# Kernel tuning notes

Hardware: AMD Instinct MI355X
Metric: run time of the kernel (lower is better)

Reference implementation:

```python
import math
import jax, jax.numpy as jnp
from jax import lax

D_MODEL = 1024
BATCH = 2
SEQ = 8192
DEPTH = 2

CHUNK = 64
D_FF = 2816
MIX_W = 256
N_BRANCH = 4
S5_GROUPS = 16
S5_GROUP_CH = MIX_W // S5_GROUPS
S5_STATE = 64
POOL_WINDOWS = (2, 4, 8, 16)
POOL_GROUP_CH = MIX_W // len(POOL_WINDOWS)
RW_HEAD = 64
RW_HEADS = MIX_W // RW_HEAD
RW_W_RANK = 64
RW_A_RANK = 64
RW_G_RANK = 128
RW_GN_EPS = 64e-5
CONV_W = 3
NORM_EPS = 1e-6
SPLIT_POINTS = tuple(MIX_W * i for i in range(1, 9))
IN_WIDTH = 8 * MIX_W + N_BRANCH * D_MODEL


def rmsnorm(x, g):
    x32 = x.astype(jnp.float32)
    y = x32 * lax.rsqrt(jnp.mean(x32 * x32, axis=-1, keepdims=True) + NORM_EPS)
    return (y * g.astype(jnp.float32)).astype(x.dtype)


def swiglu(h, w_gate, w_up, w_down):
    return (jax.nn.silu(h @ w_gate) * (h @ w_up)) @ w_down


def shift1(z):
    return jnp.pad(z, ((0, 0), (1, 0), (0, 0)))[:, :-1]


def cmul(ar, ai, br, bi):
    return ar * br - ai * bi, ar * bi + ai * br


def _linrec_combine(e1, e2):
    a1r, a1i, b1r, b1i = e1
    a2r, a2i, b2r, b2i = e2
    ar, ai = cmul(a2r, a2i, a1r, a1i)
    br, bi = cmul(a2r, a2i, b1r, b1i)
    return ar, ai, br + b2r, bi + b2i


def s5_mixer(u, lam_re, lam_im, log_dt, b_re, b_im, c_re, c_im, d, w_glu):
    f32 = jnp.float32
    bsz, s, _ = u.shape
    n_chunk = s // CHUNK
    u32 = u.astype(f32).reshape(bsz, n_chunk, CHUNK, S5_GROUPS, S5_GROUP_CH)
    lr = lam_re.astype(f32)
    li = lam_im.astype(f32)
    dt = jnp.exp(log_dt.astype(f32))[:, None]
    mag = jnp.exp(lr * dt)
    abar_re, abar_im = mag * jnp.cos(li * dt), mag * jnp.sin(li * dt)
    inv = 1.0 / (lr * lr + li * li)
    coef_re, coef_im = cmul(abar_re - 1.0, abar_im, lr * inv, -li * inv)
    bb_re, bb_im = cmul(coef_re[..., None], coef_im[..., None],
                        b_re.astype(f32), b_im.astype(f32))
    bu_re = jnp.einsum('bncgh,gph->bncgp', u32, bb_re)
    bu_im = jnp.einsum('bncgh,gph->bncgp', u32, bb_im)
    a_re = jnp.broadcast_to(abar_re, bu_re.shape)
    a_im = jnp.broadcast_to(abar_im, bu_im.shape)
    pw_re, pw_im, hl_re, hl_im = lax.associative_scan(
        _linrec_combine, (a_re, a_im, bu_re, bu_im), axis=2)
    _, _, he_re, he_im = lax.associative_scan(
        _linrec_combine,
        (pw_re[:, :, -1], pw_im[:, :, -1], hl_re[:, :, -1], hl_im[:, :, -1]), axis=1)
    pad = ((0, 0), (1, 0), (0, 0), (0, 0))
    prev_re = jnp.pad(he_re, pad)[:, :-1][:, :, None]
    prev_im = jnp.pad(he_im, pad)[:, :-1][:, :, None]
    cr, ci = cmul(pw_re, pw_im, prev_re, prev_im)
    h_re, h_im = hl_re + cr, hl_im + ci
    y = (jnp.einsum('bncgp,ghp->bncgh', h_re, c_re.astype(f32))
         - jnp.einsum('bncgp,ghp->bncgh', h_im, c_im.astype(f32)))
    y = y.reshape(bsz, s, MIX_W) + d.astype(f32) * u32.reshape(bsz, s, MIX_W)
    g = jax.nn.gelu(y)
    out = g * jax.nn.sigmoid(g @ w_glu.astype(f32))
    return out.astype(u.dtype)


def pool_mixer(u, w, scale):
    f32 = jnp.float32
    bsz, s, _ = u.shape
    u32 = u.astype(f32)
    cs = jnp.cumsum(u32, axis=1)
    t = jnp.arange(1, s + 1, dtype=f32)[None, :, None]
    outs = []
    for gi, win in enumerate(POOL_WINDOWS):
        sl = slice(gi * POOL_GROUP_CH, (gi + 1) * POOL_GROUP_CH)
        c = cs[..., sl]
        lagged = jnp.pad(c, ((0, 0), (win, 0), (0, 0)))[:, :s]
        mean = (c - lagged) / jnp.minimum(t, float(win))
        outs.append(mean - u32[..., sl])
    pooled = jnp.stack(outs, axis=2)
    y = jnp.einsum('bsgc,gcd->bsgd', pooled, w.astype(f32)).reshape(bsz, s, MIX_W)
    return (y * scale.astype(f32)).astype(u.dtype)


def rwkv7_mixer(h, r_p, k_p, v_p, mu_rkv, mu_wag, w0, w1, w2, a0, a1, a2,
                g1, g2, k_k, k_a, r_k, ln_w, ln_b):
    f32 = jnp.float32
    bsz, s, _ = r_p.shape
    r = r_p + (shift1(r_p) - r_p) * mu_rkv[0]
    k = k_p + (shift1(k_p) - k_p) * mu_rkv[1]
    v = v_p + (shift1(v_p) - v_p) * mu_rkv[2]
    hx = shift1(h) - h
    xw = h + hx * mu_wag[0]
    xa = h + hx * mu_wag[1]
    xg = h + hx * mu_wag[2]
    w_log = -jax.nn.softplus(-(w0 + jnp.tanh(xw @ w1) @ w2)) - 0.5
    decay = jnp.exp(-jnp.exp(w_log.astype(f32)))
    a = jax.nn.sigmoid((a0 + (xa @ a1) @ a2).astype(f32))
    g = jax.nn.sigmoid(xg @ g1) @ g2
    k32 = k.astype(f32)
    kk = (k32 * k_k.astype(f32)).reshape(bsz, s, RW_HEADS, RW_HEAD)
    kk = kk / jnp.maximum(jnp.sqrt(jnp.sum(kk * kk, -1, keepdims=True)), 1e-12)
    k32 = k32 * (1.0 + (a - 1.0) * k_a.astype(f32))

    def heads(z):
        return z.astype(f32).reshape(bsz, s, RW_HEADS, RW_HEAD)

    rh, kh, vh = heads(r), heads(k32), heads(v)
    kka = kk * heads(a)
    tm = lambda z: jnp.transpose(z, (1, 0, 2, 3))
    xs = (tm(rh), tm(heads(decay)), tm(kh), tm(vh), tm(kk), tm(kka))

    def step(state, inp):
        r_t, w_t, k_t, v_t, kk_t, b_t = inp
        sa = jnp.einsum('bhvk,bhk->bhv', state, -kk_t)
        state = (state * w_t[:, :, None, :] + sa[..., None] * b_t[:, :, None, :]
                 + v_t[..., None] * k_t[:, :, None, :])
        return state, jnp.einsum('bhvk,bhk->bhv', state, r_t)

    state0 = jnp.zeros((bsz, RW_HEADS, RW_HEAD, RW_HEAD), f32)
    _, o = lax.scan(step, state0, xs)
    o = jnp.transpose(o, (1, 0, 2, 3))
    mu = jnp.mean(o, -1, keepdims=True)
    var = jnp.mean(jnp.square(o - mu), -1, keepdims=True)
    o = ((o - mu) * lax.rsqrt(var + RW_GN_EPS)).reshape(bsz, s, MIX_W)
    o = o * ln_w.astype(f32) + ln_b.astype(f32)
    bonus = jnp.sum(rh * kh * r_k.astype(f32), -1, keepdims=True) * vh
    out = (o + bonus.reshape(bsz, s, MIX_W)) * g.astype(f32)
    return out.astype(h.dtype)


def short_conv_mixer(z_in, b_g, c_g, conv_w):
    z = c_g * z_in
    y = lax.conv_general_dilated(
        z, conv_w.astype(z.dtype)[:, None, :], window_strides=(1,),
        padding=((CONV_W - 1, 0),), dimension_numbers=('NWC', 'WIO', 'NWC'),
        feature_group_count=MIX_W)
    return b_g * y


def setup_inputs(seed: int = 0) -> dict:
    key = jax.random.key(seed)
    ks = iter(jax.random.split(key, 48))
    f32 = jnp.float32
    L, D, F = DEPTH, D_MODEL, D_FF
    G, P, H = S5_GROUPS, S5_STATE, S5_GROUP_CH

    def nrm(shape, scale):
        return jax.random.normal(next(ks), shape, f32) * scale

    def gain(shape):
        return 1.0 + nrm(shape, 0.02)

    def unif(shape, lo, hi):
        return jax.random.uniform(next(ks), shape, f32, lo, hi)

    inp = {}
    inp['x'] = nrm((BATCH, SEQ, D), 1.0)
    inp['ffn1_norm'] = gain((L, D))
    inp['ffn1_w_gate'] = nrm((L, D, F), D ** -0.5)
    inp['ffn1_w_up'] = nrm((L, D, F), D ** -0.5)
    inp['ffn1_w_down'] = nrm((L, F, D), F ** -0.5)
    inp['mix_norm'] = gain((L, D))
    inp['w_in'] = nrm((L, D, IN_WIDTH), D ** -0.5)
    inp['s5_lambda_re'] = -0.5 + nrm((L, G, P), 0.01)
    inp['s5_lambda_im'] = math.pi * jnp.arange(P, dtype=f32)[None, None, :] + nrm((L, G, P), 0.01)
    inp['s5_log_dt'] = unif((L, G), math.log(1e-3), math.log(1e-1))
    inp['s5_b_re'] = nrm((L, G, P, H), (2.0 * H) ** -0.5)
    inp['s5_b_im'] = nrm((L, G, P, H), (2.0 * H) ** -0.5)
    inp['s5_c_re'] = nrm((L, G, H, P), P ** -0.5)
    inp['s5_c_im'] = nrm((L, G, H, P), P ** -0.5)
    inp['s5_d'] = nrm((L, MIX_W), 1.0)
    inp['s5_w_glu'] = nrm((L, MIX_W, MIX_W), MIX_W ** -0.5)
    inp['pool_w'] = nrm((L, len(POOL_WINDOWS), POOL_GROUP_CH, POOL_GROUP_CH), POOL_GROUP_CH ** -0.5)
    inp['pool_scale'] = 1.0 + nrm((L, MIX_W), 0.1)
    inp['rwkv_mu_rkv'] = unif((L, 3, MIX_W), 0.0, 1.0)
    inp['rwkv_mu_wag'] = unif((L, 3, D), 0.0, 1.0)
    inp['rwkv_w0'] = jnp.linspace(-6.5, -1.5, MIX_W, dtype=f32)[None, :] + nrm((L, MIX_W), 0.1)
    inp['rwkv_w1'] = nrm((L, D, RW_W_RANK), D ** -0.5)
    inp['rwkv_w2'] = nrm((L, RW_W_RANK, MIX_W), 0.1 * RW_W_RANK ** -0.5)
    inp['rwkv_a0'] = nrm((L, MIX_W), 0.1)
    inp['rwkv_a1'] = nrm((L, D, RW_A_RANK), D ** -0.5)
    inp['rwkv_a2'] = nrm((L, RW_A_RANK, MIX_W), 0.5 * RW_A_RANK ** -0.5)
    inp['rwkv_g1'] = nrm((L, D, RW_G_RANK), D ** -0.5)
    inp['rwkv_g2'] = nrm((L, RW_G_RANK, MIX_W), RW_G_RANK ** -0.5)
    inp['rwkv_k_k'] = 0.85 + nrm((L, MIX_W), 0.02)
    inp['rwkv_k_a'] = gain((L, MIX_W))
    inp['rwkv_r_k'] = nrm((L, RW_HEADS, RW_HEAD), 0.1)
    inp['rwkv_ln_w'] = gain((L, MIX_W))
    inp['rwkv_ln_b'] = nrm((L, MIX_W), 0.02)
    inp['conv_w'] = nrm((L, CONV_W, MIX_W), CONV_W ** -0.5)
    inp['w_branch'] = nrm((L, N_BRANCH, MIX_W, D), MIX_W ** -0.5)
    inp['w_out'] = nrm((L, D, D), D ** -0.5)
    inp['ffn2_norm'] = gain((L, D))
    inp['ffn2_w_gate'] = nrm((L, D, F), D ** -0.5)
    inp['ffn2_w_up'] = nrm((L, D, F), D ** -0.5)
    inp['ffn2_w_down'] = nrm((L, F, D), F ** -0.5)
    inp['final_norm'] = gain((D,))
    return inp


def reference(x, ffn1_norm, ffn1_w_gate, ffn1_w_up, ffn1_w_down, mix_norm, w_in,
              s5_lambda_re, s5_lambda_im, s5_log_dt, s5_b_re, s5_b_im, s5_c_re, s5_c_im,
              s5_d, s5_w_glu, pool_w, pool_scale, rwkv_mu_rkv, rwkv_mu_wag, rwkv_w0,
              rwkv_w1, rwkv_w2, rwkv_a0, rwkv_a1, rwkv_a2, rwkv_g1, rwkv_g2, rwkv_k_k,
              rwkv_k_a, rwkv_r_k, rwkv_ln_w, rwkv_ln_b, conv_w, w_branch, w_out,
              ffn2_norm, ffn2_w_gate, ffn2_w_up, ffn2_w_down, final_norm):
    bsz, s, _ = x.shape
    for l in range(DEPTH):
        x = x + 0.5 * swiglu(rmsnorm(x, ffn1_norm[l]), ffn1_w_gate[l], ffn1_w_up[l], ffn1_w_down[l])
        h = rmsnorm(x, mix_norm[l])
        p = h @ w_in[l]
        u_a, u_b, r_p, k_p, v_p, z_in, b_g, c_g, gate_pre = jnp.split(p, SPLIT_POINTS, axis=-1)
        y_a = s5_mixer(u_a, s5_lambda_re[l], s5_lambda_im[l], s5_log_dt[l], s5_b_re[l],
                       s5_b_im[l], s5_c_re[l], s5_c_im[l], s5_d[l], s5_w_glu[l])
        y_b = pool_mixer(u_b, pool_w[l], pool_scale[l])
        y_c = rwkv7_mixer(h, r_p, k_p, v_p, rwkv_mu_rkv[l], rwkv_mu_wag[l], rwkv_w0[l],
                          rwkv_w1[l], rwkv_w2[l], rwkv_a0[l], rwkv_a1[l], rwkv_a2[l],
                          rwkv_g1[l], rwkv_g2[l], rwkv_k_k[l], rwkv_k_a[l], rwkv_r_k[l],
                          rwkv_ln_w[l], rwkv_ln_b[l])
        y_d = short_conv_mixer(z_in, b_g, c_g, conv_w[l])
        ys = jnp.stack([y_a, y_b, y_c, y_d], axis=2)
        branches = jnp.einsum('bsgc,gcd->bsgd', ys, w_branch[l])
# ... rest of the reference not shown
```

## Files before the change

### kernel.hip

```cpp
#include <hip/hip_runtime.h>
#include <hip/hip_cooperative_groups.h>
#include <cstdio>
#include <cstdint>
#include <cstddef>
namespace cg = cooperative_groups;
namespace pg8 {
#define PG8_LAS __attribute__((address_space(3)))
typedef unsigned short bf16_t;
typedef short bf16x8 __attribute__((ext_vector_type(8)));
typedef float f32x4 __attribute__((ext_vector_type(4)));
typedef unsigned u32x4 __attribute__((ext_vector_type(4)));
constexpr int BM = 256, BK = 64, HALF = 128, HTB = HALF * BK * 2  , STAGE_BYTES = 8 * HTB, NXCD = 8, WGM = 8;

__host__ __device__ __forceinline__ int lds_byte(int r, int c) { const int st = (r >> 4) * 2 + (c >> 5), rr = r & 15, cc = c & 31, ob = rr * 64 + cc * 2; return st * 1024 + (ob ^ (((ob >> 9) & 1) << 5)); }
__host__ __device__ __forceinline__ void stage_rc(int b, int& R, int& C) { const int st = b / 1024, sb = b % 1024, swz = sb ^ (((sb >> 9) & 1) << 5); R = (st >> 1) * 16 + swz / 64; C = (st & 1) * 32 + (swz % 64) / 2; }
__host__ __device__ __forceinline__ int perm32(int rho) { const int n = rho >> 4, i = rho & 15; return 8 * (i >> 2) + 4 * n + (i & 3); }

struct Unit { int pm, pn, g; };
struct Gemm { const bf16_t* A; const bf16_t* Bt; int M, N, K, nseg; };

struct StaticOrder {
    int nM, nN, nwg, G, c;
    __host__ __device__ void init(int M, int N, int G_, int c_) { nM = M / BM; nN = N / BM; nwg = nM * nN; G = G_; c = c_; }
    __host__ __device__ bool next(int i, Unit& u) const {
// ... 310 lines not shown

__device__ __forceinline__ unsigned f2bf(float f) { unsigned u = __builtin_bit_cast(unsigned, f); return (u + 0x7fffu + ((u >> 16) & 1u)) >> 16; }
__device__ __forceinline__ unsigned pk2(float lo, float hi) { return f2bf(lo) | (f2bf(hi) << 16); }
#define LDS_WAIT() asm volatile("s_waitcnt lgkmcnt(0)" ::: "memory")
template <int CTRL> __device__ __forceinline__ float dppx(float x) { return __builtin_bit_cast(float, __builtin_amdgcn_update_dpp(0, __builtin_bit_cast(int, x), CTRL, 0xf, 0xf, true)); }
__device__ __forceinline__ float allreduce16(float x) { x += dppx<0xB1>(x); x += dppx<0x4E>(x); x += dppx<0x141>(x); x += dppx<0x140>(x); return x; }
__device__ __forceinline__ float wave_sum(float x) { x = allreduce16(x); x += __shfl_xor(x, 16); x += __shfl_xor(x, 32); return x; }
__device__ __forceinline__ float sigmoidf_(float x) { return 1.0f / (1.0f + __expf(-x)); }

__device__ __forceinline__ int tr_rowmap(int mode, int j, int row0) {
    if (mode == 0) return row0 + j;
    if (mode == 1) return 8 * (j >> 2) + (j & 3);
    if (mode == 2) return 8 * (j >> 2) + 4 + (j & 3);
    const int g = j >> 10, d = j & 1023;
    const int pn = 4 * (d >> 8) + 2 * ((d >> 7) & 1) + ((d >> 4) & 1);
    return 256 * pn + 128 * (g >> 1) + 32 * ((d >> 5) & 3) + 16 * (g & 1) + 4 * ((d >> 2) & 3) + (d & 3);
}
__device__ __forceinline__ void tr_item(const float* W, int ldw, int K, int N, bf16_t* WT, int mode, int row0, const float* s1, const float* s2, int smode, LAS float* scr, int item, int lane) {
    const int nblk = N / 32, kb = item / nblk, nb = item % nblk, k0 = 64 * kb, n0 = 32 * nb;
#pragma unroll 8
    for (int i = 0; i < 32; ++i) { const int kk = 2 * i + (lane >> 5); const int k = k0 + kk; float sc = 1.0f;
        if (s1) sc = s1[k];
        if (smode == 1) sc *= s2[k]; else if (smode == 2) sc *= (1.0f - s2[k]);
        scr[kk * 33 + (lane & 31)] = W[(size_t)k * ldw + n0 + (lane & 31)] * sc; }
    LDS_WAIT(); asm volatile("" ::: "memory");
    const int c = lane & 7;
#pragma unroll
    for (int j = 0; j < 4; ++j) { const int n = (lane >> 3) + 8 * j; const LAS float* s = scr + (8 * c) * 33 + n;
        u32x4 o; o.x = pk2(s[0 * 33], s[1 * 33]); o.y = pk2(s[2 * 33], s[3 * 33]); o.z = pk2(s[4 * 33], s[5 * 33]); o.w = pk2(s[6 * 33], s[7 * 33]);
        *(u32x4*)(WT + (size_t)tr_rowmap(mode, n0 + n, row0) * K + k0 + 8 * c) = o; }
    LDS_WAIT(); asm volatile("" ::: "memory");
}
#define TRJ(W_, ldw_, K_, N_, dst_, mode_, row0_, s1_, s2_, smode_) { const int ni_ = ((K_) / 64) * ((N_) / 32); if (r >= 0 && r < ni_) tr_item(W_, ldw_, K_, N_, dst_, mode_, row0_, s1_, s2_, smode_, scr, r, F.lane); r -= ni_; }
__device__ __forceinline__ void conv_first_half(Frame& F, int l) {
    LAS float* scr = (LAS float*)(F.lds + F.wave * 16384);
    const int gw = F.bx * NWAVES + F.wave, NGW = F.G * NWAVES;
    unsigned char* wb = F.ws + WS_W;
    const float* n1 = F.in[1] + (size_t)l * DM; const float* nm = F.in[5] + (size_t)l * DM; const float* mu = F.in[19] + (size_t)l * 3 * DM;
    const float* w1 = F.in[21] + (size_t)l * DM * 64; const float* a1 = F.in[24] + (size_t)l * DM * 64; const float* g1 = F.in[26] + (size_t)l * DM * 128;
    bf16_t* ina = (bf16_t*)(wb + W_INA);
    for (int it = gw;; it += NGW) { int r = it;
        TRJ(F.in[2] + (size_t)l * DM * FF, FF, DM, FF, (bf16_t*)(wb + W_GU1), 1, 0, n1, nullptr, 0)
        TRJ(F.in[3] + (size_t)l * DM * FF, FF, DM, FF, (bf16_t*)(wb + W_GU1), 2, 0, n1, nullptr, 0)
        TRJ(F.in[4] + (size_t)l * FF * DM, DM, FF, DM, (bf16_t*)(wb + W_D1), 0, 0, nullptr, nullptr, 0)
        TRJ(F.in[6] + (size_t)l * DM * INW, INW, DM, 2048, ina, 0, 0, nm, nullptr, 0)
        TRJ(w1, 64, DM, 64, ina, 0, 2048, nm, mu, 2)
        TRJ(a1, 64, DM, 64, ina, 0, 2112, nm, mu + DM, 2)
        TRJ(g1, 128, DM, 128, ina, 0, 2176, nm, mu + 2 * DM, 2)
        TRJ(w1, 64, DM, 64, ina, 0, 2304, nm, mu, 1)
        TRJ(a1, 64, DM, 64, ina, 0, 2368, nm, mu + DM, 1)
        TRJ(g1, 128, DM, 128, ina, 0, 2432, nm, mu + 2 * DM, 1)
        if (r >= 0) break; }
}
__device__ __forceinline__ void conv_second_half(Frame& F, int l) {
    LAS float* scr = (LAS float*)(F.lds + F.wave * 16384);
    const int gw = F.bx * NWAVES + F.wave, NGW = F.G * NWAVES;
    unsigned char* wb = F.ws + WS_W;
    const float* nm = F.in[5] + (size_t)l * DM; const float* n2 = F.in[36] + (size_t)l * DM;
    for (int it = gw;; it += NGW) { int r = it;
        TRJ(F.in[6] + (size_t)l * DM * INW + 2048, INW, DM, 4096, (bf16_t*)(wb + W_ING), 3, 0, nm, nullptr, 0)
        TRJ(F.in[34] + (size_t)l * DM * DM, DM, DM, DM, (bf16_t*)(wb + W_BR), 0, 0, nullptr, nullptr, 0)
        TRJ(F.in[35] + (size_t)l * DM * DM, DM, DM, DM, (bf16_t*)(wb + W_O), 0, 0, nullptr, nullptr, 0)
        TRJ(F.in[37] + (size_t)l * DM * FF, FF, DM, FF, (bf16_t*)(wb + W_GU2), 1, 0, n2, nullptr, 0)
        TRJ(F.in[38] + (size_t)l * DM * FF, FF, DM, FF, (bf16_t*)(wb + W_GU2), 2, 0, n2, nullptr, 0)
        TRJ(F.in[39] + (size_t)l * FF * DM, DM, FF, DM, (bf16_t*)(wb + W_D2), 0, 0, nullptr, nullptr, 0)
        TRJ(F.in[15] + (size_t)l * 256 * 256, 256, 256, 256, (bf16_t*)(wb + W_GLU), 0, 0, nullptr, nullptr, 0)
        if (r >= 0) break; }
}
__device__ __forceinline__ void prep_x(Frame& F) {
    const int gw = F.bx * NWAVES + F.wave, NGW = F.G * NWAVES;
    const float* x = F.in[0];
    for (int m = gw; m < TT; m += NGW) {
        const f32x4* xr = (const f32x4*)(x + (size_t)m * DM) + F.lane; float s = 0.f;
        unsigned long long* o8 = (unsigned long long*)(F.B1 + (size_t)m * DM) + F.lane;
#pragma unroll
        for (int j = 0; j < 4; ++j) { const f32x4 v = xr[64 * j]; s += (v[0] * v[0] + v[1] * v[1]) + (v[2] * v[2] + v[3] * v[3]);
            o8[64 * j] = (unsigned long long)pk2(v[0], v[1]) | ((unsigned long long)pk2(v[2], v[3]) << 32); }
        s += __shfl_xor(s, 1); s += __shfl_xor(s, 2);
        if ((F.lane & 3) == 0) F.SS[(size_t)m * 16 + (F.lane >> 2)] = s;
    }
}
__device__ __forceinline__ void final_norm(Frame& F) {
    const int gw = F.bx * NWAVES + F.wave, NGW = F.G * NWAVES;
    const f32x4* gn = (const f32x4*)F.in[40] + F.lane;
    for (int m = gw; m < TT; m += NGW) {
        const float rs = pg8::row_rstd(F.SS, m);
        f32x4* xr = (f32x4*)(F.X + (size_t)m * DM) + F.lane;
#pragma unroll
        for (int j = 0; j < 4; ++j) { const f32x4 v = xr[64 * j]; xr[64 * j] = v * rs * gn[64 * j]; }
    }
}

struct S5Par { float ar, ai; float bbr[16], bbi[16]; };
__device__ __forceinline__ void s5_params(Frame& F, int l, int g, int p, S5Par& P) {
    asm volatile("" : "+v"(p));
    const float lr = F.in[7][((size_t)l * 16 + g) * 64 + p], li = F.in[8][((size_t)l * 16 + g) * 64 + p], dt = expf(F.in[9][l * 16 + g]);
    const float mag = expf(lr * dt); P.ar = mag * cosf(li * dt); P.ai = mag * sinf(li * dt);
    const float inv = 1.0f / (lr * lr + li * li); const float qr = lr * inv, qi = -li * inv;
    const float cr = (P.ar - 1.0f) * qr - P.ai * qi, ci = (P.ar - 1.0f) * qi + P.ai * qr;
    const f32x4* br = (const f32x4*)(F.in[10] + (((size_t)l * 16 + g) * 64 + p) * 16); const f32x4* bi = (const f32x4*)(F.in[11] + (((size_t)l * 16 + g) * 64 + p) * 16);
#pragma unroll
    for (int q = 0; q < 4; ++q) { const f32x4 a = br[q], b = bi[q];
#pragma unroll
        for (int i = 0; i < 4; ++i) { P.bbr[4 * q + i] = cr * a[i] - ci * b[i]; P.bbi[4 * q + i] = cr * b[i] + ci * a[i]; } }
}
__device__ __forceinline__ void s5_step(const S5Par& P, const LAS float* urow, float& hr, float& hi) {
    const LAS f32x4* u4 = (const LAS f32x4*)urow; float bur = 0.f, bui = 0.f;
#pragma unroll
    for (int q = 0; q < 4; ++q) { const f32x4 u = u4[q];
#pragma unroll
        for (int i = 0; i < 4; ++i) { bur += P.bbr[4 * q + i] * u[i]; bui += P.bbi[4 * q + i] * u[i]; } }
    const float nr = P.ar * hr - P.ai * hi + bur, ni = P.ar * hi + P.ai * hr + bui; hr = nr; hi = ni;
}
__device__ __forceinline__ void load_u5_tile(Frame& F, int t0, LAS float* ubuf) {
    for (int i = F.tid; i < 64 * 64; i += NTHR) { const int t = i >> 6, q = i & 63; const h16x4 v = *(const h16x4*)(F.U5 + (size_t)(t0 + t) * 256 + 4 * q);
        f32x4 f; f[0] = (float)v[0]; f[1] = (float)v[1]; f[2] = (float)v[2]; f[3] = (float)v[3]; *(LAS f32x4*)(ubuf + t * 256 + 4 * q) = f; }
}


template <bool FIRST> __device__ __forceinline__ void mv32(LAS float* accp, float init, const LAS float* hb, const float* wsrc, int ldw) {
    float w[32];
    asm volatile("" : "+v"(wsrc));
#pragma unroll
    for (int j = 0; j < 32; ++j) w[j] = wsrc[(size_t)j * ldw];
#pragma unroll 2
    for (int tt = 0; tt < 32; ++tt) { const LAS f32x4* h4 = (const LAS f32x4*)(hb + tt * 256); float a = FIRST ? init : accp[tt * 256];
#pragma unroll
        for (int q = 0; q < 8; ++q) { const f32x4 v = h4[q]; a += v[0] * w[4 * q] + v[1] * w[4 * q + 1] + v[2] * w[4 * q + 2] + v[3] * w[4 * q + 3]; }
        accp[tt * 256] = a; }
}
__device__ __forceinline__ void m1_phase(Frame& F, int l) {
    conv_second_half(F, l);
    __syncthreads();
    LAS float* ubuf = (LAS float*)F.lds;
    LAS float* pl = (LAS float*)(F.lds + 65536);
    const int tid = F.tid, lane = F.lane, wave = F.wave;
    const int ch = tid & 255, half = tid >> 8;
    for (int c = F.bx; c < TT / 64; c += F.G) {
        const int t0 = c * 64, tb = t0 + half * 32, sb = tb & (SEQ - 1);
        load_u5_tile(F, t0, ubuf);
        {
            const int grp = ch >> 6, win = 2 << grp;
            const h16* up = F.PP + (size_t)tb * 1792 + ch;
            float s = 0.f;
            for (int j = 1; j <= win; ++j) if (sb - j >= 0) s += (float)up[-(ptrdiff_t)j * 1792];
            for (int tt = 0; tt < 32; ++tt) { const float u = (float)up[(size_t)tt * 1792]; s += u; const int pos = sb + tt;
                if (pos - win >= 0) s -= (float)up[(ptrdiff_t)(tt - win) * 1792];
                const float cnt = (float)((pos + 1 < win) ? (pos + 1) : win);
                pl[(half * 32 + tt) * 256 + ch] = s / cnt - u; }
        }
        {
            const h16* zp = F.PP + (size_t)tb * 1792 + 1024 + ch;
            const float cw0 = F.in[33][((size_t)l * 3 + 0) * 256 + ch], cw1 = F.in[33][((size_t)l * 3 + 1) * 256 + ch], cw2 = F.in[33][((size_t)l * 3 + 2) * 256 + ch];
            float z2 = 0.f, z1 = 0.f;
            if (sb >= 1) z1 = (float)zp[-(ptrdiff_t)1792 + 512] * (float)zp[-(ptrdiff_t)1792];
            if (sb >= 2) z2 = (float)zp[-(ptrdiff_t)2 * 1792 + 512] * (float)zp[-(ptrdiff_t)2 * 1792];
            for (int tt = 0; tt < 32; ++tt) { const h16* q = zp + (size_t)tt * 1792; const float z0 = (float)q[512] * (float)q[0];
                const float y = (float)q[256] * (cw0 * z2 + cw1 * z1 + cw2 * z0);
                F.B2[(size_t)(tb + tt) * 1024 + 768 + ch] = (bf16_t)f2bf(y); z2 = z1; z1 = z0; }
        }
        __syncthreads();
#pragma unroll 1
        for (int gi = 0; gi < 2; ++gi) { const int g = wave + 8 * gi; S5Par P; s5_params(F, l, g, lane, P); float hr = 0.f, hi = 0.f;
#pragma unroll 2
            for (int j = 0; j < 64; ++j) s5_step(P, ubuf + j * 256 + g * 16, hr, hi);
            *(f32x2*)(F.E + (((size_t)c * 16 + g) * 64 + lane) * 2) = (f32x2){hr, hi}; }
        __syncthreads();
        LAS float* accu = ubuf + half * 32 * 256 + ch;
        LAS float* accp = pl + half * 32 * 256 + ch;
        {
            const int grp = ch >> 6, d = ch & 63;
            const float* pw = F.in[16] + (((size_t)l * 4 + grp) * 64) * 64 + d;
            mv32<true>(accu, 0.f, pl + half * 32 * 256 + grp * 64, pw, 64);
            mv32<false>(accu, 0.f, pl + half * 32 * 256 + grp * 64 + 32, pw + 32 * 64, 64);
            const float sc = F.in[17][(size_t)l * 256 + ch];
#pragma unroll 4
            for (int tt = 0; tt < 32; ++tt) F.B2[(size_t)(tb + tt) * 1024 + 256 + ch] = (bf16_t)f2bf(accu[tt * 256] * sc);
        }
        __syncthreads();
#pragma unroll 4
        for (int tt = 0; tt < 32; ++tt) { const int t = tb + tt; float pre = (float)F.L16[(size_t)t * 512 + ch];
            if (sb + tt > 0) pre += (float)F.L16[(size_t)(t - 1) * 512 + 256 + ch];
            float a = pre; if (ch < 64) a = tanhf(pre); else if (ch >= 128) a = sigmoidf_(pre);
            ubuf[(half * 32 + tt) * 256 + ch] = a; }
        __syncthreads();
        const int hb = (t0 / SEQ) * 4 + (ch >> 6);
        unsigned char* rwb = F.RW + ((size_t)hb * SEQ + sb) * 896;
        const int cl = ch & 63;
        const LAS float* hrow = ubuf + half * 32 * 256;
        {
            const float* wp = F.in[22] + (size_t)l * 64 * 256 + ch;
            mv32<true>(accp, F.in[20][(size_t)l * 256 + ch], hrow, wp, 256);
            mv32<false>(accp, 0.f, hrow + 32, wp + 32 * 256, 256);
#pragma unroll 2
            for (int tt = 0; tt < 32; ++tt) { const float z = -accp[tt * 256]; const float sp = fmaxf(z, 0.f) + log1pf(expf(-fabsf(z)));
                const float wlog = -sp - 0.5f; const float dec = expf(-expf(wlog));
                *(float*)(rwb + (size_t)tt * 896 + cl * 4) = dec; }
        }
        {
            const float* gp = F.in[27] + (size_t)l * 128 * 256 + ch;
            mv32<true>(accp, 0.f, hrow + 128, gp, 256);
#pragma unroll 1
            for (int kc = 1; kc < 4; ++kc) mv32<false>(accp, 0.f, hrow + 128 + kc * 32, gp + (size_t)kc * 32 * 256, 256);
#pragma unroll 4
            for (int tt = 0; tt < 32; ++tt) F.G16[(size_t)(tb + tt) * 256 + ch] = (h16)accp[tt * 256];
        }
        {
            const float* ap = F.in[25] + (size_t)l * 64 * 256 + ch;
            mv32<true>(accp, F.in[23][(size_t)l * 256 + ch], hrow + 64, ap, 256);
            mv32<false>(accp, 0.f, hrow + 96, ap + 32 * 256, 256);
            const float mur = F.in[18][((size_t)l * 3 + 0) * 256 + ch], muk = F.in[18][((size_t)l * 3 + 1) * 256 + ch], muv = F.in[18][((size_t)l * 3 + 2) * 256 + ch];
            const float kkw = F.in[28][(size_t)l * 256 + ch], kaw = F.in[29][(size_t)l * 256 + ch];
            const h16* pp = F.PP + (size_t)tb * 1792 + 256 + ch;
            float rprev = 0.f, kprev = 0.f, vprev = 0.f;
            if (sb > 0) { rprev = (float)pp[-(ptrdiff_t)1792]; kprev = (float)pp[-(ptrdiff_t)1792 + 256]; vprev = (float)pp[-(ptrdiff_t)1792 + 512]; }
#pragma unroll 2
            for (int tt = 0; tt < 32; ++tt) { const float a = sigmoidf_(accp[tt * 256]);
                const h16* q = pp + (size_t)tt * 1792; const float rp = (float)q[0], kp = (float)q[256], vp = (float)q[512];
                const float r = rp + (rprev - rp) * mur, k = kp + (kprev - kp) * muk, v = vp + (vprev - vp) * muv;
                rprev = rp; kprev = kp; vprev = vp;
                const float kkv = k * kkw; const float nrm = sqrtf(wave_sum(kkv * kkv)); const float kk = kkv / fmaxf(nrm, 1e-12f);
                const float kt = k * (1.0f + (a - 1.0f) * kaw); const float bb = kk * a;
                h16* o = (h16*)(rwb + (size_t)tt * 896 + 256) + cl;
                o[0] = (h16)r; o[64] = (h16)kt; o[128] = (h16)v; o[192] = (h16)kk; o[256] = (h16)bb; }
        }
        __syncthreads();
    }
}

constexpr int SC_STEPS = 32, SC_FL = SC_STEPS * 384;
__device__ __forceinline__ void scan_load(const unsigned char* src, int cc, int lt, u32x4 (&rg)[7]) {
#pragma unroll
    for (int n = 0; n < 7; ++n) { const int i = lt + 256 * n, step = i / 56, j = i % 56;
        rg[n] = *(const u32x4*)(src + ((size_t)cc * SC_STEPS + step) * 896 + (j < 16 ? j * 16 : 256 + (j - 16) * 16)); }
}
__device__ __forceinline__ void scan_store(LAS float* buf, int lt, const u32x4 (&rg)[7]) {
#pragma unroll
    for (int n = 0; n < 7; ++n) { const int i = lt + 256 * n, step = i / 56, j = i % 56;
        if (j < 16) { *(LAS u32x4*)(buf + step * 384 + j * 4) = rg[n]; }
        else { const int a = (j - 16) >> 3, e = (j - 16) & 7; const h16x8 h = __builtin_bit_cast(h16x8, rg[n]); f32x4 lo, hi;
            lo[0] = (float)h[0]; lo[1] = (float)h[1]; lo[2] = (float)h[2]; lo[3] = (float)h[3]; hi[0] = (float)h[4]; hi[1] = (float)h[5]; hi[2] = (float)h[6]; hi[3] = (float)h[7];
            LAS f32x4* d = (LAS f32x4*)(buf + step * 384 + 64 + a * 64 + e * 8); d[0] = lo; d[1] = hi; } }
}
#define RAW_BAR() do { asm volatile("s_waitcnt lgkmcnt(0)" ::: "memory"); __builtin_amdgcn_s_barrier(); asm volatile("" ::: "memory"); } while (0)
__device__ __forceinline__ void rwkv_scan(Frame& F) {
    const int blk = F.bx, hb = blk >> 2, q = blk & 3, b = hb >> 2, h = hb & 3;
    const unsigned char* src = F.RW + (size_t)hb * SEQ * 896;
    LAS float* buf = (LAS float*)F.lds;
    LAS float* obuf = (LAS float*)(F.lds + 2 * SC_FL * 4);
    const int wave = F.wave, lane = F.lane; const bool loader = wave >= 4; const int lt = F.tid - 256;
    constexpr int NCH = SEQ / SC_STEPS;
    u32x4 rg[7];
    if (loader) { scan_load(src, 0, lt, rg); scan_store(buf, lt, rg); scan_load(src, 1, lt, rg); }
    RAW_BAR();
    float S0 = 0.f, S1 = 0.f, S2 = 0.f, S3 = 0.f;
    const int rl = (wave & 3) * 4 + (lane >> 4), row = q * 16 + rl, ks = lane & 15;
    float* Og = F.O + ((size_t)b * SEQ) * 256 + h * 64 + q * 16;
#pragma unroll 1
    for (int cc = 0; cc < NCH; ++cc) {
        if (loader) {
            if (cc > 0) { const LAS float* ob = obuf + ((cc - 1) & 1) * 512;
#pragma unroll
                for (int n = 0; n < 2; ++n) { const int i = lt + 256 * n; Og[((size_t)(cc - 1) * SC_STEPS + (i >> 4)) * 256 + (i & 15)] = ob[i]; } }
            if (cc + 1 < NCH) { scan_store(buf + ((cc + 1) & 1) * SC_FL, lt, rg); if (cc + 2 < NCH) scan_load(src, cc + 2, lt, rg); }
        } else {
            const LAS float* bb = buf + (cc & 1) * SC_FL; LAS float* ob = obuf + (cc & 1) * 512;
#pragma unroll 4
            for (int s = 0; s < SC_STEPS; ++s) { const LAS float* p = bb + s * 384;
                const f32x4 w = *(const LAS f32x4*)(p + 4 * ks), r = *(const LAS f32x4*)(p + 64 + 4 * ks), k = *(const LAS f32x4*)(p + 128 + 4 * ks);
                const f32x4 kk = *(const LAS f32x4*)(p + 256 + 4 * ks), bv = *(const LAS f32x4*)(p + 320 + 4 * ks); const float v = p[192 + row];
                float sa = (S0 * kk[0] + S1 * kk[1]) + (S2 * kk[2] + S3 * kk[3]); sa = allreduce16(sa); const float nsa = -sa;
                S0 = S0 * w[0] + (v * k[0] + nsa * bv[0]); S1 = S1 * w[1] + (v * k[1] + nsa * bv[1]); S2 = S2 * w[2] + (v * k[2] + nsa * bv[2]); S3 = S3 * w[3] + (v * k[3] + nsa * bv[3]);
                float o = (S0 * r[0] + S1 * r[1]) + (S2 * r[2] + S3 * r[3]); o = allreduce16(o);
                if (ks == 0) ob[s * 16 + rl] = o; }
        }
        RAW_BAR();
    }
    if (loader) { const LAS float* ob = obuf + ((NCH - 1) & 1) * 512;
#pragma unroll
        for (int n = 0; n < 2; ++n) { const int i = lt + 256 * n; Og[((size_t)(NCH - 1) * SC_STEPS + (i >> 4)) * 256 + (i & 15)] = ob[i]; } }
    RAW_BAR();
}
__device__ __forceinline__ float gelu_tanh(float x) { const float u = 0.7978845608028654f * (x + 0.044715f * x * x * x); return 0.5f * x * (1.0f + tanhf(u)); }
__device__ __forceinline__ void s5_pass2(Frame& F, int l, int c) {
    LAS float* ubuf = (LAS float*)F.lds;
    LAS float* ybuf = (LAS float*)(F.lds + 65536);
    const int t0 = c * 64, lane = F.lane, wave = F.wave, cb0 = c & ~127;
    load_u5_tile(F, t0, ubuf);
    __syncthreads();
#pragma unroll 1
    for (int gi = 0; gi < 2; ++gi) { const int g = wave + 8 * gi; S5Par P; s5_params(F, l, g, lane, P);
        float cr[16], ci[16]; int lane_l = lane; asm volatile("" : "+v"(lane_l));
#pragma unroll
        for (int hh = 0; hh < 16; ++hh) { cr[hh] = F.in[12][(((size_t)l * 16 + g) * 16 + hh) * 64 + lane_l]; ci[hh] = F.in[13][(((size_t)l * 16 + g) * 16 + hh) * 64 + lane_l]; }
        float pr = P.ar, pi = P.ai;
#pragma unroll
        for (int s = 0; s < 6; ++s) { const float nr = pr * pr - pi * pi, ni = 2.0f * pr * pi; pr = nr; pi = ni; }
        float hr = 0.f, hi = 0.f;
#pragma unroll 2
        for (int c2 = cb0; c2 < c; ++c2) { const f32x2 e = *(const f32x2*)(F.E + (((size_t)c2 * 16 + g) * 64 + lane) * 2);
            const float nr = pr * hr - pi * hi + e[0], ni = pr * hi + pi * hr + e[1]; hr = nr; hi = ni; }
#pragma unroll 1
        for (int j = 0; j < 64; ++j) { s5_step(P, ubuf + j * 256 + g * 16, hr, hi); float keep = 0.f;
#pragma unroll
            for (int hh = 0; hh < 16; ++hh) { const float s = wave_sum(hr * cr[hh] - hi * ci[hh]); keep = (lane == hh) ? s : keep; }
            if (lane < 16) ybuf[j * 256 + g * 16 + lane] = keep; }
    }
    __syncthreads();
    { const int ch = F.tid & 255, half = F.tid >> 8; const float dd = F.in[14][(size_t)l * 256 + ch];
        for (int tt = 0; tt < 32; ++tt) { const int tl = half * 32 + tt; const float y = ybuf[tl * 256 + ch] + dd * ubuf[tl * 256 + ch];
            F.GL[(size_t)(t0 + tl) * 256 + ch] = (bf16_t)f2bf(gelu_tanh(y)); } }
    __syncthreads();
}
__device__ __forceinline__ void m2_phase(Frame& F, int l) {
#ifndef NO_SCAN
    int bxs = F.bx; asm volatile("" : "+s"(bxs));
    if (bxs < 32) { rwkv_scan(F); return; }
#endif
#ifndef NO_P2
    for (int c = F.bx - 32; c < TT / 64; c += F.G - 32) s5_pass2(F, l, c);
#endif
}
__device__ __forceinline__ void rwkv_post(Frame& F, int l) {
    const int gw = F.bx * NWAVES + F.wave, NGW = F.G * NWAVES, lane = F.lane;
    for (int it = gw; it < TT * 4; it += NGW) { const int t = it >> 2, hh = it & 3, c = hh * 64 + lane;
        const float o = F.O[(size_t)t * 256 + c];
        const float mu = wave_sum(o) * (1.0f / 64.0f); const float d = o - mu; const float var = wave_sum(d * d) * (1.0f / 64.0f);
        const float on = d * rsqrtf(var + 64e-5f) * F.in[31][(size_t)l * 256 + c] + F.in[32][(size_t)l * 256 + c];
        const int b = t / SEQ, pos = t & (SEQ - 1);
        const h16* rw = (const h16*)(F.RW + ((size_t)(b * 4 + hh) * SEQ + pos) * 896 + 256) + lane;
        const float r = (float)rw[0], k = (float)rw[64], v = (float)rw[128];
        const float bs = wave_sum(r * k * F.in[30][(size_t)l * 256 + c]);
        const float out = (on + bs * v) * (float)F.G16[(size_t)t * 256 + c];
        F.B2[(size_t)t * 1024 + 512 + c] = (bf16_t)f2bf(out); }
}

constexpr int NPH = 25;
#ifndef PHMASK
#define PHMASK 0xFFFF
#endif
#define PHON(k) (((PHMASK) >> (k)) & 1)
template <int PH> __device__ __forceinline__ void run_phase(const int wave_s, unsigned char* lds_raw) {
    typedef pg8::StaticOrder SO;
    int tid = wave_s * 64 + (int)__builtin_amdgcn_mbcnt_hi(~0u, __builtin_amdgcn_mbcnt_lo(~0u, 0u)); asm volatile("" : "+v"(tid));
    int G = gridDim.x, bx = blockIdx.x; asm volatile("" : "+s"(G), "+s"(bx));
    const __attribute__((address_space(4))) unsigned char* ka = (const __attribute__((address_space(4))) unsigned char*)__builtin_amdgcn_kernarg_segment_ptr();
    asm volatile("" : "+s"(ka));
    const __attribute__((address_space(4))) Args* ap = (const __attribute__((address_space(4))) Args*)ka;
    Frame F;
    F.lds = (LAS unsigned char*)lds_raw;
    F.tid = tid; F.lane = tid & 63; F.wave = __builtin_amdgcn_readfirstlane(tid >> 6); F.G = G; F.bx = bx;
    F.in = (in_t)ka; F.X = ap->out; F.ws = ap->ws;
    unsigned char* ws = F.ws;
    F.SS = (float*)(ws + WS_SS); F.E = (float*)(ws + WS_E); F.B1 = (bf16_t*)(ws + WS_B1); F.B2 = (bf16_t*)(ws + WS_B2);
    unsigned char* z = ws + WS_Z;
    F.HID = (bf16_t*)(z + Z_HID); F.GL = (bf16_t*)(z + Z_GL); F.U5 = (h16*)(z + Z_U5); F.PP = (h16*)(z + Z_PP); F.L16 = (h16*)(z + Z_L16); F.G16 = (h16*)(z + Z_G16); F.R = (h16*)(z + Z_R);
    F.O = (float*)(z + Z_O); F.RW = z + Z_RW;
    if constexpr (PH == 0) { conv_first_half(F, 0); prep_x(F); }
    else { constexpr int l = (PH - 1) / 12, k = (PH - 1) % 12;
        if constexpr (k == 0) { pg8::Gemm g{F.B1, (const bf16_t*)(ws + WS_W + W_GU1), TT, 2 * FF, DM, 1}; SO S; S.init(TT, 2 * FF, G, bx); pg8::EpiGU E{F.HID, F.SS}; pg8::gemm_phase<pg8::EpiGU, SO, true, true>(F.lds, g, S, E, tid); }
        else if constexpr (k == 1) { pg8::Gemm g{F.HID, (const bf16_t*)(ws + WS_W + W_D1), TT, DM, FF, 1}; SO S; S.init(TT, DM, G, bx); pg8::EpiDown E{l == 0 ? F.in[0] : F.X, F.X, F.B1, F.SS, 0.5f}; pg8::gemm_phase<pg8::EpiDown, SO, true, true>(F.lds, g, S, E, tid); }
        else if constexpr (k == 2) { pg8::Gemm g{F.B1, (const bf16_t*)(ws + WS_W + W_INA), TT, 2560, DM, 1}; SO S; S.init(TT, 2560, G, bx); pg8::EpiInA E{F.U5, F.PP, F.L16, F.SS}; pg8::gemm_phase<pg8::EpiInA, SO, true, true>(F.lds, g, S, E, tid); }
        else if constexpr (k == 3) { m1_phase(F, l); }
        else if constexpr (k == 4) { m2_phase(F, l); }
        else if constexpr (k == 5) { { pg8::Gemm g{F.GL, (const bf16_t*)(ws + WS_W + W_GLU), TT, 256, 256, 1}; SO S; S.init(TT, 256, G, bx); pg8::EpiGlu E{F.GL, F.B2}; pg8::gemm_phase<pg8::EpiGlu, SO, true, true>(F.lds, g, S, E, tid); } rwkv_post(F, l); }
        else if constexpr (k == 6) { pg8::Gemm g{F.B1, (const bf16_t*)(ws + WS_W + W_ING), TT, 4096, DM, 1}; SO S; S.init(TT, 4096, G, bx); pg8::EpiGate E{F.R, F.SS}; pg8::gemm_phase<pg8::EpiGate, SO, true, true>(F.lds, g, S, E, tid); }
        else if constexpr (k == 7) { pg8::Gemm g{F.B2, (const bf16_t*)(ws + WS_W + W_BR), TT, DM, DM, 4}; pg8::SegOrder4 S; S.so.init(TT, DM, G, bx); pg8::EpiBranch E{F.R, F.B1}; pg8::gemm_phase<pg8::EpiBranch, pg8::SegOrder4, true, true>(F.lds, g, S, E, tid); }
        else if constexpr (k == 8) { pg8::Gemm g{F.B1, (const bf16_t*)(ws + WS_W + W_O), TT, DM, DM, 1}; SO S; S.init(TT, DM, G, bx); pg8::EpiDown E{F.X, F.X, F.B2, F.SS, 1.0f}; pg8::gemm_phase<pg8::EpiDown, SO, true, true>(F.lds, g, S, E, tid); }
        else if constexpr (k == 9) { pg8::Gemm g{F.B2, (const bf16_t*)(ws + WS_W + W_GU2), TT, 2 * FF, DM, 1}; SO S; S.init(TT, 2 * FF, G, bx); pg8::EpiGU E{F.HID, F.SS}; pg8::gemm_phase<pg8::EpiGU, SO, true, true>(F.lds, g, S, E, tid); }
        else if constexpr (k == 10) { pg8::Gemm g{F.HID, (const bf16_t*)(ws + WS_W + W_D2), TT, DM, FF, 1}; SO S; S.init(TT, DM, G, bx); pg8::EpiDown E{F.X, F.X, F.B1, F.SS, 0.5f}; pg8::gemm_phase<pg8::EpiDown, SO, true, true>(F.lds, g, S, E, tid); }
        else { if constexpr (l == 0) conv_first_half(F, 1); else final_norm(F); }
    }
}
#define PHASE(k) if (ph_lo <= (k) && (k) < ph_hi) { run_phase<(k)>(wave_s, lds_raw); if ((k) + 1 < ph_hi) { __syncthreads(); cg::this_grid().sync(); } }
__global__ void __launch_bounds__(NTHR, 2) mk_fwd(Args args) {
    extern __shared__ __attribute__((aligned(16))) unsigned char lds_raw[];
    const int ph_lo = args.ph_lo, ph_hi = args.ph_hi;
    const int wave_s = __builtin_amdgcn_readfirstlane((int)threadIdx.x >> 6);
    PHASE(0) PHASE(1) PHASE(2) PHASE(3) PHASE(4) PHASE(5) PHASE(6) PHASE(7) PHASE(8) PHASE(9) PHASE(10) PHASE(11) PHASE(12)
    PHASE(13) PHASE(14) PHASE(15) PHASE(16) PHASE(17) PHASE(18) PHASE(19) PHASE(20) PHASE(21) PHASE(22) PHASE(23) PHASE(24)
}

extern "C" void kernel_launch(void* const* d_in, const int* in_sizes, int n_in, void* d_out, int out_size, void* d_ws, size_t ws_size, hipStream_t stream) {
    static int grid = 0;
    if (grid == 0) {
        if (n_in != 41 || out_size != TT * DM || ws_size < WS_END) { fprintf(stderr, "kernel_launch: unexpected shapes (n_in %d out %d ws %zu)\n", n_in, out_size, ws_size); grid = -1; return; }
        int dev = 0, cus = 0, per_cu = 0;
        (void)hipGetDevice(&dev); (void)hipDeviceGetAttribute(&cus, hipDeviceAttributeMultiprocessorCount, dev);
        if (hipFuncSetAttribute((const void*)mk_fwd, hipFuncAttributeMaxDynamicSharedMemorySize, LDS_BYTES) != hipSuccess) { fprintf(stderr, "kernel_launch: hipFuncSetAttribute failed\n"); grid = -1; return; }
        if (hipOccupancyMaxActiveBlocksPerMultiprocessor(&per_cu, (const void*)mk_fwd, NTHR, LDS_BYTES) != hipSuccess || per_cu < 1) { fprintf(stderr, "kernel_launch: occupancy query says %d\n", per_cu); per_cu = 1; }
        (void)hipGetLastError();
        grid = cus * (per_cu >= 1 ? 1 : 1);
        if (grid < 64) { fprintf(stderr, "kernel_launch: grid %d too small\n", grid); }
    }
    if (grid < 0) return;
    Args a{};
    for (int i = 0; i < 41; ++i) a.in[i] = (const float*)d_in[i];
    a.out = (float*)d_out; a.ws = (unsigned char*)d_ws;
#if ONE_LAUNCH
    a.ph_lo = 0; a.ph_hi = NPH;
    void* kargs[] = {&a};
    hipError_t e = hipLaunchCooperativeKernel((const void*)mk_fwd, dim3(grid), dim3(NTHR), kargs, LDS_BYTES, stream);
    if (e != hipSuccess) fprintf(stderr, "cooperative launch failed: %s (grid %d)\n", hipGetErrorString(e), grid);
#else
    for (int ph = 0; ph < NPH; ++ph) { a.ph_lo = ph; a.ph_hi = ph + 1; hipLaunchKernelGGL(mk_fwd, dim3(grid), dim3(NTHR), LDS_BYTES, stream, a); }
#endif
}
```

Measured before the change: 5.638 ms.

## Rework RWKV scan pipeline, DPP reductions in S5, move weight prep off m1

Moves the second-half weight conversion out of the m1 phase and into the tail of the S5 pass-2 phase, run by blocks past index 32, so m1 no longer waits on it. The RWKV-7 scan now uses 16-step chunks with software-prefetched LDS operands, packed f32x2 FMAs, raised wave priority and a summed per-lane flush. The S5 output reduction replaces 16 full wave sums with a DPP butterfly. Several loops get higher unroll factors, and a REPMASK debug macro can repeat a phase. The changes target latency in serial scans and phase imbalance, at the cost of more outer scan iterations and higher register pressure.

```diff
diff --git a/kernel.hip b/kernel.hip
--- a/kernel.hip
+++ b/kernel.hip
@@ -386,9 +386,9 @@
         TRJ(g1, 128, DM, 128, ina, 0, 2432, nm, mu + 2 * DM, 1)
         if (r >= 0) break; }
 }
-__device__ __forceinline__ void conv_second_half(Frame& F, int l) {
+__device__ __forceinline__ void conv_second_half(Frame& F, int l, int b0) {
     LAS float* scr = (LAS float*)(F.lds + F.wave * 16384);
-    const int gw = F.bx * NWAVES + F.wave, NGW = F.G * NWAVES;
+    const int gw = (F.bx - b0) * NWAVES + F.wave, NGW = (F.G - b0) * NWAVES;
     unsigned char* wb = F.ws + WS_W;
     const float* nm = F.in[5] + (size_t)l * DM; const float* n2 = F.in[36] + (size_t)l * DM;
     for (int it = gw;; it += NGW) { int r = it;
@@ -464,8 +464,6 @@
         accp[tt * 256] = a; }
 }
 __device__ __forceinline__ void m1_phase(Frame& F, int l) {
-    conv_second_half(F, l);
-    __syncthreads();
     LAS float* ubuf = (LAS float*)F.lds;
     LAS float* pl = (LAS float*)(F.lds + 65536);
     const int tid = F.tid, lane = F.lane, wave = F.wave;
@@ -478,6 +476,7 @@
             const h16* up = F.PP + (size_t)tb * 1792 + ch;
             float s = 0.f;
             for (int j = 1; j <= win; ++j) if (sb - j >= 0) s += (float)up[-(ptrdiff_t)j * 1792];
+#pragma unroll 8
             for (int tt = 0; tt < 32; ++tt) { const float u = (float)up[(size_t)tt * 1792]; s += u; const int pos = sb + tt;
                 if (pos - win >= 0) s -= (float)up[(ptrdiff_t)(tt - win) * 1792];
                 const float cnt = (float)((pos + 1 < win) ? (pos + 1) : win);
@@ -489,6 +488,7 @@
             float z2 = 0.f, z1 = 0.f;
             if (sb >= 1) z1 = (float)zp[-(ptrdiff_t)1792 + 512] * (float)zp[-(ptrdiff_t)1792];
             if (sb >= 2) z2 = (float)zp[-(ptrdiff_t)2 * 1792 + 512] * (float)zp[-(ptrdiff_t)2 * 1792];
+#pragma unroll 8
             for (int tt = 0; tt < 32; ++tt) { const h16* q = zp + (size_t)tt * 1792; const float z0 = (float)q[512] * (float)q[0];
                 const float y = (float)q[256] * (cw0 * z2 + cw1 * z1 + cw2 * z0);
                 F.B2[(size_t)(tb + tt) * 1024 + 768 + ch] = (bf16_t)f2bf(y); z2 = z1; z1 = z0; }
@@ -512,7 +512,7 @@
             for (int tt = 0; tt < 32; ++tt) F.B2[(size_t)(tb + tt) * 1024 + 256 + ch] = (bf16_t)f2bf(accu[tt * 256] * sc);
         }
         __syncthreads();
-#pragma unroll 4
+#pragma unroll 8
         for (int tt = 0; tt < 32; ++tt) { const int t = tb + tt; float pre = (float)F.L16[(size_t)t * 512 + ch];
             if (sb + tt > 0) pre += (float)F.L16[(size_t)(t - 1) * 512 + 256 + ch];
             float a = pre; if (ch < 64) a = tanhf(pre); else if (ch >= 128) a = sigmoidf_(pre);
@@ -548,7 +548,7 @@
             const h16* pp = F.PP + (size_t)tb * 1792 + 256 + ch;
             float rprev = 0.f, kprev = 0.f, vprev = 0.f;
             if (sb > 0) { rprev = (float)pp[-(ptrdiff_t)1792]; kprev = (float)pp[-(ptrdiff_t)1792 + 256]; vprev = (float)pp[-(ptrdiff_t)1792 + 512]; }
-#pragma unroll 2
+#pragma unroll 8
             for (int tt = 0; tt < 32; ++tt) { const float a = sigmoidf_(accp[tt * 256]);
                 const h16* q = pp + (size_t)tt * 1792; const float rp = (float)q[0], kp = (float)q[256], vp = (float)q[512];
                 const float r = rp + (rprev - rp) * mur, k = kp + (kprev - kp) * muk, v = vp + (vprev - vp) * muv;
@@ -562,21 +562,28 @@
     }
 }
 
-constexpr int SC_STEPS = 32, SC_FL = SC_STEPS * 384;
-__device__ __forceinline__ void scan_load(const unsigned char* src, int cc, int lt, u32x4 (&rg)[7]) {
-#pragma unroll
-    for (int n = 0; n < 7; ++n) { const int i = lt + 256 * n, step = i / 56, j = i % 56;
-        rg[n] = *(const u32x4*)(src + ((size_t)cc * SC_STEPS + step) * 896 + (j < 16 ? j * 16 : 256 + (j - 16) * 16)); }
-}
-__device__ __forceinline__ void scan_store(LAS float* buf, int lt, const u32x4 (&rg)[7]) {
-#pragma unroll
-    for (int n = 0; n < 7; ++n) { const int i = lt + 256 * n, step = i / 56, j = i % 56;
+constexpr int SC_STEPS = 16, SC_FL = SC_STEPS * 384;
+constexpr int SC_PIECES = SC_STEPS * 56;
+constexpr int SC_OB = SC_STEPS * 256;
+__device__ __forceinline__ void scan_load(const unsigned char* src, int cc, int lt, u32x4 (&rg)[4]) {
+#pragma unroll
+    for (int n = 0; n < 4; ++n) { const int i = lt + 256 * n; if (i < SC_PIECES) { const int step = i / 56, j = i % 56;
+        rg[n] = *(const u32x4*)(src + ((size_t)cc * SC_STEPS + step) * 896 + (j < 16 ? j * 16 : 256 + (j - 16) * 16)); } }
+}
+__device__ __forceinline__ void scan_store(LAS float* buf, int lt, const u32x4 (&rg)[4]) {
+#pragma unroll
+    for (int n = 0; n < 4; ++n) { const int i = lt + 256 * n; if (i < SC_PIECES) { const int step = i / 56, j = i % 56;
         if (j < 16) { *(LAS u32x4*)(buf + step * 384 + j * 4) = rg[n]; }
         else { const int a = (j - 16) >> 3, e = (j - 16) & 7; const h16x8 h = __builtin_bit_cast(h16x8, rg[n]); f32x4 lo, hi;
             lo[0] = (float)h[0]; lo[1] = (float)h[1]; lo[2] = (float)h[2]; lo[3] = (float)h[3]; hi[0] = (float)h[4]; hi[1] = (float)h[5]; hi[2] = (float)h[6]; hi[3] = (float)h[7];
-            LAS f32x4* d = (LAS f32x4*)(buf + step * 384 + 64 + a * 64 + e * 8); d[0] = lo; d[1] = hi; } }
+            LAS f32x4* d = (LAS f32x4*)(buf + step * 384 + 64 + a * 64 + e * 8); d[0] = lo; d[1] = hi; } } }
 }
 #define RAW_BAR() do { asm volatile("s_waitcnt lgkmcnt(0)" ::: "memory"); __builtin_amdgcn_s_barrier(); asm volatile("" ::: "memory"); } while (0)
+__device__ __forceinline__ void scan_flush(const LAS float* ob, float* Og, int cc, int lt) {
+    const LAS f32x4* p = (const LAS f32x4*)(ob + lt * 16); const f32x4 a = p[0], b = p[1], c = p[2], d = p[3];
+    const float o = (((a[0] + a[1]) + (a[2] + a[3])) + ((b[0] + b[1]) + (b[2] + b[3]))) + (((c[0] + c[1]) + (c[2] + c[3])) + ((d[0] + d[1]) + (d[2] + d[3])));
+    Og[((size_t)cc * SC_STEPS + (lt >> 4)) * 256 + (lt & 15)] = o;
+}
 __device__ __forceinline__ void rwkv_scan(Frame& F) {
     const int blk = F.bx, hb = blk >> 2, q = blk & 3, b = hb >> 2, h = hb & 3;
     const unsigned char* src = F.RW + (size_t)hb * SEQ * 896;
@@ -584,35 +591,44 @@
     LAS float* obuf = (LAS float*)(F.lds + 2 * SC_FL * 4);
     const int wave = F.wave, lane = F.lane; const bool loader = wave >= 4; const int lt = F.tid - 256;
     constexpr int NCH = SEQ / SC_STEPS;
-    u32x4 rg[7];
+    u32x4 rg[4];
     if (loader) { scan_load(src, 0, lt, rg); scan_store(buf, lt, rg); scan_load(src, 1, lt, rg); }
+    else __builtin_amdgcn_s_setprio(3);
     RAW_BAR();
-    float S0 = 0.f, S1 = 0.f, S2 = 0.f, S3 = 0.f;
+    f32x2 S01 = {0.f, 0.f}, S23 = {0.f, 0.f};
     const int rl = (wave & 3) * 4 + (lane >> 4), row = q * 16 + rl, ks = lane & 15;
     float* Og = F.O + ((size_t)b * SEQ) * 256 + h * 64 + q * 16;
 #pragma unroll 1
     for (int cc = 0; cc < NCH; ++cc) {
         if (loader) {
-            if (cc > 0) { const LAS float* ob = obuf + ((cc - 1) & 1) * 512;
-#pragma unroll
-                for (int n = 0; n < 2; ++n) { const int i = lt + 256 * n; Og[((size_t)(cc - 1) * SC_STEPS + (i >> 4)) * 256 + (i & 15)] = ob[i]; } }
+            if (cc > 0) scan_flush(obuf + ((cc - 1) & 1) * SC_OB, Og, cc - 1, lt);
             if (cc + 1 < NCH) { scan_store(buf + ((cc + 1) & 1) * SC_FL, lt, rg); if (cc + 2 < NCH) scan_load(src, cc + 2, lt, rg); }
         } else {
-            const LAS float* bb = buf + (cc & 1) * SC_FL; LAS float* ob = obuf + (cc & 1) * 512;
-#pragma unroll 4
-            for (int s = 0; s < SC_STEPS; ++s) { const LAS float* p = bb + s * 384;
-                const f32x4 w = *(const LAS f32x4*)(p + 4 * ks), r = *(const LAS f32x4*)(p + 64 + 4 * ks), k = *(const LAS f32x4*)(p + 128 + 4 * ks);
-                const f32x4 kk = *(const LAS f32x4*)(p + 256 + 4 * ks), bv = *(const LAS f32x4*)(p + 320 + 4 * ks); const float v = p[192 + row];
-                float sa = (S0 * kk[0] + S1 * kk[1]) + (S2 * kk[2] + S3 * kk[3]); sa = allreduce16(sa); const float nsa = -sa;
-                S0 = S0 * w[0] + (v * k[0] + nsa * bv[0]); S1 = S1 * w[1] + (v * k[1] + nsa * bv[1]); S2 = S2 * w[2] + (v * k[2] + nsa * bv[2]); S3 = S3 * w[3] + (v * k[3] + nsa * bv[3]);
-                float o = (S0 * r[0] + S1 * r[1]) + (S2 * r[2] + S3 * r[3]); o = allreduce16(o);
-                if (ks == 0) ob[s * 16 + rl] = o; }
+            const LAS float* bb = buf + (cc & 1) * SC_FL + 4 * ks; const LAS float* vb = buf + (cc & 1) * SC_FL + 192 + row;
+            LAS float* ob = obuf + (cc & 1) * SC_OB + rl * 16 + ks;
+            f32x4 w_[2], r_[2], k_[2], kk_[2], b_[2]; float v_[2];
+#define SC_LD(s_, j_) do { const LAS float* p_ = bb + (s_) * 384; w_[j_] = *(const LAS f32x4*)(p_); r_[j_] = *(const LAS f32x4*)(p_ + 64); k_[j_] = *(const LAS f32x4*)(p_ + 128); \
+                kk_[j_] = *(const LAS f32x4*)(p_ + 256); b_[j_] = *(const LAS f32x4*)(p_ + 320); v_[j_] = vb[(s_) * 384]; } while (0)
+            SC_LD(0, 0);
+#pragma unroll
+            for (int s = 0; s < SC_STEPS; ++s) { const int j = s & 1;
+                if (s + 1 < SC_STEPS) SC_LD(s + 1, j ^ 1);
+                const f32x4 w = w_[j], r = r_[j], k = k_[j], kk = kk_[j], bv = b_[j]; const float v = v_[j];
+                f32x2 t = S01 * (f32x2){kk[0], kk[1]}; t = __builtin_elementwise_fma(S23, (f32x2){kk[2], kk[3]}, t);
+                float sa = t[0] + t[1]; sa = allreduce16(sa);
+                const f32x2 ns = {-sa, -sa}, vv = {v, v};
+                const f32x2 u01 = __builtin_elementwise_fma(ns, (f32x2){bv[0], bv[1]}, vv * (f32x2){k[0], k[1]});
+                const f32x2 u23 = __builtin_elementwise_fma(ns, (f32x2){bv[2], bv[3]}, vv * (f32x2){k[2], k[3]});
+                S01 = __builtin_elementwise_fma(S01, (f32x2){w[0], w[1]}, u01); S23 = __builtin_elementwise_fma(S23, (f32x2){w[2], w[3]}, u23);
+                f32x2 o = S01 * (f32x2){r[0], r[1]}; o = __builtin_elementwise_fma(S23, (f32x2){r[2], r[3]}, o);
+                ob[s * 256] = o[0] + o[1];
+                __builtin_amdgcn_sched_barrier(0); }
+#undef SC_LD
         }
         RAW_BAR();
     }
-    if (loader) { const LAS float* ob = obuf + ((NCH - 1) & 1) * 512;
-#pragma unroll
-        for (int n = 0; n < 2; ++n) { const int i = lt + 256 * n; Og[((size_t)(NCH - 1) * SC_STEPS + (i >> 4)) * 256 + (i & 15)] = ob[i]; } }
+    if (loader) scan_flush(obuf + ((NCH - 1) & 1) * SC_OB, Og, NCH - 1, lt);
+    else __builtin_amdgcn_s_setprio(0);
     RAW_BAR();
 }
 __device__ __forceinline__ float gelu_tanh(float x) { const float u = 0.7978845608028654f * (x + 0.044715f * x * x * x); return 0.5f * x * (1.0f + tanhf(u)); }
@@ -634,11 +650,20 @@
 #pragma unroll 2
         for (int c2 = cb0; c2 < c; ++c2) { const f32x2 e = *(const f32x2*)(F.E + (((size_t)c2 * 16 + g) * 64 + lane) * 2);
             const float nr = pr * hr - pi * hi + e[0], ni = pr * hi + pi * hr + e[1]; hr = nr; hi = ni; }
+        const bool b3 = (lane & 8) != 0, b2 = (lane & 4) != 0, b1 = (lane & 2) != 0, b0 = (lane & 1) != 0;
 #pragma unroll 1
-        for (int j = 0; j < 64; ++j) { s5_step(P, ubuf + j * 256 + g * 16, hr, hi); float keep = 0.f;
-#pragma unroll
-            for (int hh = 0; hh < 16; ++hh) { const float s = wave_sum(hr * cr[hh] - hi * ci[hh]); keep = (lane == hh) ? s : keep; }
-            if (lane < 16) ybuf[j * 256 + g * 16 + lane] = keep; }
+        for (int j = 0; j < 64; ++j) { s5_step(P, ubuf + j * 256 + g * 16, hr, hi);
+            float v8[8], v4[4], v2[2];
+#pragma unroll
+            for (int i = 0; i < 8; ++i) { const float lo = hr * cr[i] - hi * ci[i], hv = hr * cr[i + 8] - hi * ci[i + 8];
+                const float keep = b3 ? hv : lo, send = b3 ? lo : hv; v8[i] = keep + dppx<0x140>(send); }
+#pragma unroll
+            for (int i = 0; i < 4; ++i) { const float keep = b2 ? v8[i + 4] : v8[i], send = b2 ? v8[i] : v8[i + 4]; v4[i] = keep + dppx<0x141>(send); }
+#pragma unroll
+            for (int i = 0; i < 2; ++i) { const float keep = b1 ? v4[i + 2] : v4[i], send = b1 ? v4[i] : v4[i + 2]; v2[i] = keep + dppx<0x4E>(send); }
+            float y = (b0 ? v2[1] : v2[0]) + dppx<0xB1>(b0 ? v2[0] : v2[1]);
+            y += __shfl_xor(y, 16); y += __shfl_xor(y, 32);
+            if (lane < 16) ybuf[j * 256 + g * 16 + lane] = y; }
     }
     __syncthreads();
     { const int ch = F.tid & 255, half = F.tid >> 8; const float dd = F.in[14][(size_t)l * 256 + ch];
@@ -653,6 +678,7 @@
 #endif
 #ifndef NO_P2
     for (int c = F.bx - 32; c < TT / 64; c += F.G - 32) s5_pass2(F, l, c);
+    conv_second_half(F, l, 32);
 #endif
 }
 __device__ __forceinline__ void rwkv_post(Frame& F, int l) {
@@ -706,7 +732,13 @@
         else { if constexpr (l == 0) conv_first_half(F, 1); else final_norm(F); }
     }
 }
-#define PHASE(k) if (ph_lo <= (k) && (k) < ph_hi) { run_phase<(k)>(wave_s, lds_raw); if ((k) + 1 < ph_hi) { __syncthreads(); cg::this_grid().sync(); } }
+#ifndef REPMASK
+#define REPMASK 0
+#endif
+#define SEAM() do { __syncthreads(); cg::this_grid().sync(); } while (0)
+#define PHASE(k) if (ph_lo <= (k) && (k) < ph_hi) { run_phase<(k)>(wave_s, lds_raw); \
+    if ((k) >= 1 && ((REPMASK >> (((k) - 1) % 12)) & 1)) { SEAM(); run_phase<(k)>(wave_s, lds_raw); } \
+    if ((k) + 1 < ph_hi) SEAM(); }
 __global__ void __launch_bounds__(NTHR, 2) mk_fwd(Args args) {
     extern __shared__ __attribute__((aligned(16))) unsigned char lds_raw[];
     const int ph_lo = args.ph_lo, ph_hi = args.ph_hi;
```

Result: faster. 4.853 ms (-13.9%).
